# Performance work log

Hardware: AMD Instinct MI355X
Metric: run time of the kernel (lower is better)

## Reference

```python
"""Hybrid bidirectional encoder trunk (Hymba-style parallel head groups) applied to two request groups with shared weights.

Inputs:
  x_prompt (BATCH, SEQ, D_MODEL), x_sample (DEC_BATCH, DEC_SEQ, D_MODEL), plus per-layer weights stacked on a leading DEPTH axis.
Outputs:
  (y_prompt (BATCH, SEQ, D_MODEL), y_sample (DEC_BATCH, DEC_SEQ, D_MODEL)).

Per layer (pre-RMSNorm, plain residual adds):
  h += 1/2 * SwiGLU_1(rms(h))
  h += W_out [ branch_rms(attn) | branch_rms(fourier) | branch_rms(conv) ],
       all three branches read slices of ONE combined input projection of rms(h)
  h += 1/2 * SwiGLU_2(rms(h))
16 learned meta tokens are prepended before layer 0 and dropped after the final RMSNorm.
"""
import math
import jax, jax.numpy as jnp
from jax import lax

D_MODEL = 1024
BATCH = 16
SEQ = 2048
DEPTH = 4
DEC_BATCH = 4
DEC_SEQ = 4096

N_META = 16
D_MIX = D_MODEL
HEAD_DIM = 64
N_Q_HEADS = 8
N_KV_HEADS = 2
Q_PER_KV = N_Q_HEADS // N_KV_HEADS
D_ATTN = N_Q_HEADS * HEAD_DIM
D_KV = N_KV_HEADS * HEAD_DIM
WINDOW = 128
BLOCK = 128
D_FOURIER = D_MIX // 4
FOURIER_GROUP = 64
N_FOURIER_GROUPS = D_FOURIER // FOURIER_GROUP
D_CONV = D_MIX - D_ATTN - D_FOURIER
CONV_WIDTH = 31
D_IN = D_ATTN + 2 * D_KV + D_FOURIER + 2 * D_CONV
D_FF = ((8 * D_MODEL // 3 + 127) // 128) * 128
EPS = 1e-6
NEG = -1e30


def rms_norm(x, g):
    xf = x.astype(jnp.float32)
    y = xf * lax.rsqrt(jnp.mean(xf * xf, axis=-1, keepdims=True) + EPS)
    return (y * g.astype(jnp.float32)).astype(x.dtype)


def swiglu(x, w_gate, w_up, w_down):
    return (jax.nn.silu(x @ w_gate) * (x @ w_up)) @ w_down


def alibi_slopes():
    i = jnp.arange(1, N_Q_HEADS + 1, dtype=jnp.float32)
    return jnp.exp2(-8.0 * i / N_Q_HEADS)


def windowed_gqa(q, k, v, sink):
    """q: (B, L, Hq, dh); k, v: (B, L, Hkv, dh); L = N_META + S. Returns (B, L, Hq*dh).
    Each query sees: the 16 meta keys (global, no distance penalty), keys with |t-s| <= WINDOW
    (ALiBi penalty), and a per-head sink logit. Banded blocks of BLOCK queries vs 3*BLOCK keys;
    the meta tokens sit at the end of a leading partial block so real-token blocks keep their boundaries."""
    B, L = q.shape[0], q.shape[1]
    lead = BLOCK - N_META
    nb = (L - N_META) // BLOCK + 1
    scale = 1.0 / math.sqrt(HEAD_DIM)
    qb = jnp.pad(q, ((0, 0), (lead, 0), (0, 0), (0, 0))).reshape(B, nb, BLOCK, N_KV_HEADS, Q_PER_KV, HEAD_DIM)

    def band(t):
        tp = jnp.pad(t, ((0, 0), (BLOCK + lead, BLOCK), (0, 0), (0, 0))).reshape(B, nb + 2, BLOCK, N_KV_HEADS, HEAD_DIM)
        return jnp.concatenate([tp[:, :-2], tp[:, 1:-1], tp[:, 2:]], axis=2)

    kb, vb = band(k), band(v)
    km, vm = k[:, :N_META], v[:, :N_META]

    qpos = (jnp.arange(nb * BLOCK) - lead).reshape(nb, BLOCK)
    kpos = jnp.arange(nb)[:, None] * BLOCK + jnp.arange(3 * BLOCK)[None, :] - BLOCK - lead
    dist = jnp.abs(qpos[:, :, None] - kpos[:, None, :])
    kvalid = (kpos >= N_META) & (kpos < L)
    valid = (dist <= WINDOW) & kvalid[:, None, :]
    slopes = alibi_slopes()
    bias = jnp.where(valid[:, None], -slopes[None, :, None, None] * dist[:, None].astype(jnp.float32), NEG)
    bias = bias.reshape(nb, N_KV_HEADS, Q_PER_KV, BLOCK, 3 * BLOCK)

    s_band = jnp.einsum('bnqhgd,bnkhd->bnhgqk', qb, kb).astype(jnp.float32) * scale + bias
    s_meta = jnp.einsum('bnqhgd,bmhd->bnhgqm', qb, km).astype(jnp.float32) * scale
    s_sink = jnp.broadcast_to(sink.astype(jnp.float32).reshape(1, 1, N_KV_HEADS, Q_PER_KV, 1, 1),
                              s_meta.shape[:-1] + (1,))
    p = jax.nn.softmax(jnp.concatenate([s_meta, s_band, s_sink], axis=-1), axis=-1)
    p_meta = p[..., :N_META].astype(v.dtype)
    p_band = p[..., N_META:N_META + 3 * BLOCK].astype(v.dtype)
    o = (jnp.einsum('bnhgqm,bmhd->bnqhgd', p_meta, vm)
         + jnp.einsum('bnhgqk,bnkhd->bnqhgd', p_band, vb))
    return o.reshape(B, nb * BLOCK, D_ATTN)[:, lead:]


def fourier_mix(u):
    """u: (B, L, D_FOURIER). Real part of the orthonormal 2-D DFT over (positions, channels) per 64-channel group."""
    B, L, _ = u.shape
    ug = u.reshape(B, L, N_FOURIER_GROUPS, FOURIER_GROUP).astype(jnp.float32)
    f = jnp.fft.fft2(ug, axes=(1, 3), norm="ortho").real
    return f.reshape(B, L, D_FOURIER).astype(u.dtype)


def conv_module(a, gate, w_dw, b_dw, ln_g, ln_b):
    """Conformer conv module body: GLU -> centred depthwise conv (31) -> LayerNorm over channels -> swish.
    a, gate: (B, L, D_CONV). The final pointwise projection is the conv slice of the shared output projection."""
    u = a * jax.nn.sigmoid(gate)
    y = lax.conv_general_dilated(u, w_dw[:, None, :], window_strides=(1,),
                                 padding=[(CONV_WIDTH // 2, CONV_WIDTH // 2)],
                                 dimension_numbers=('NWC', 'WIO', 'NWC'),
                                 feature_group_count=D_CONV) + b_dw
    yf = y.astype(jnp.float32)
    mu = jnp.mean(yf, axis=-1, keepdims=True)
    var = jnp.mean(jnp.square(yf - mu), axis=-1, keepdims=True)
    yn = (yf - mu) * lax.rsqrt(var + EPS) * ln_g.astype(jnp.float32) + ln_b.astype(jnp.float32)
    return jax.nn.silu(yn).astype(a.dtype)


def hybrid_mixer(h, w_in, w_dw, b_dw, ln_g, ln_b, sink, g_branch, w_out):
    B, L, _ = h.shape
    z = h @ w_in
    c1 = D_ATTN
    c2 = c1 + D_KV
    c3 = c2 + D_KV
    c4 = c3 + D_FOURIER
    c5 = c4 + D_CONV
    q, k, v, uf, ua, ug = jnp.split(z, [c1, c2, c3, c4, c5], axis=-1)
    o_attn = windowed_gqa(q.reshape(B, L, N_Q_HEADS, HEAD_DIM),
                          k.reshape(B, L, N_KV_HEADS, HEAD_DIM),
                          v.reshape(B, L, N_KV_HEADS, HEAD_DIM), sink)
    o_four = fourier_mix(uf)
    o_conv = conv_module(ua, ug, w_dw, b_dw, ln_g, ln_b)
    o = jnp.concatenate([
        rms_norm(o_attn, g_branch[:D_ATTN]),
        rms_norm(o_four, g_branch[D_ATTN:D_ATTN + D_FOURIER]),
        rms_norm(o_conv, g_branch[D_ATTN + D_FOURIER:]),
    ], axis=-1)
    return o @ w_out


def encoder_trunk(x, meta_tokens, ffn1_norm, ffn1_w_gate, ffn1_w_up, ffn1_w_down,
                  mix_norm, w_in, conv_w_dw, conv_b_dw, conv_ln_g, conv_ln_b, attn_sink,
                  branch_norm, w_out, ffn2_norm, ffn2_w_gate, ffn2_w_up, ffn2_w_down, final_norm):
    B = x.shape[0]
    meta = jnp.broadcast_to(meta_tokens.astype(x.dtype)[None], (B, N_META, D_MODEL))
    h = jnp.concatenate([meta, x], axis=1)
    for l in range(DEPTH):
        h = h + 0.5 * swiglu(rms_norm(h, ffn1_norm[l]), ffn1_w_gate[l], ffn1_w_up[l], ffn1_w_down[l])
        h = h + hybrid_mixer(rms_norm(h, mix_norm[l]), w_in[l], conv_w_dw[l], conv_b_dw[l],
                             conv_ln_g[l], conv_ln_b[l], attn_sink[l], branch_norm[l], w_out[l])
        h = h + 0.5 * swiglu(rms_norm(h, ffn2_norm[l]), ffn2_w_gate[l], ffn2_w_up[l], ffn2_w_down[l])
    return rms_norm(h, final_norm)[:, N_META:]


def setup_inputs(seed: int = 0) -> dict:
    key = jax.random.key(seed)
    ks = jax.random.split(key, 24)
    f32 = jnp.float32

    def nrm(k, shape, scale):
        return jax.random.normal(k, shape, f32) * scale

    def gain(k, shape):
        return 1.0 + 0.02 * jax.random.normal(k, shape, f32)

    return {
        "x_prompt": nrm(ks[0], (BATCH, SEQ, D_MODEL), 1.0),
        "x_sample": nrm(ks[1], (DEC_BATCH, DEC_SEQ, D_MODEL), 1.0),
        "meta_tokens": nrm(ks[2], (N_META, D_MODEL), 1.0),
        "ffn1_norm": gain(ks[3], (DEPTH, D_MODEL)),
        "ffn1_w_gate": nrm(ks[4], (DEPTH, D_MODEL, D_FF), D_MODEL ** -0.5),
        "ffn1_w_up": nrm(ks[5], (DEPTH, D_MODEL, D_FF), D_MODEL ** -0.5),
        "ffn1_w_down": nrm(ks[6], (DEPTH, D_FF, D_MODEL), D_FF ** -0.5),
        "mix_norm": gain(ks[7], (DEPTH, D_MODEL)),
        "w_in": nrm(ks[8], (DEPTH, D_MODEL, D_IN), D_MODEL ** -0.5),
        "conv_w_dw": nrm(ks[9], (DEPTH, CONV_WIDTH, D_CONV), CONV_WIDTH ** -0.5),
        "conv_b_dw": nrm(ks[10], (DEPTH, D_CONV), 0.01),
        "conv_ln_g": gain(ks[11], (DEPTH, D_CONV)),
        "conv_ln_b": nrm(ks[12], (DEPTH, D_CONV), 0.01),
        "attn_sink": nrm(ks[13], (DEPTH, N_Q_HEADS), 0.5),
        "branch_norm": gain(ks[14], (DEPTH, D_MIX)),
        "w_out": nrm(ks[15], (DEPTH, D_MIX, D_MODEL), D_MIX ** -0.5),
        "ffn2_norm": gain(ks[16], (DEPTH, D_MODEL)),
        "ffn2_w_gate": nrm(ks[17], (DEPTH, D_MODEL, D_FF), D_MODEL ** -0.5),
        "ffn2_w_up": nrm(ks[18], (DEPTH, D_MODEL, D_FF), D_MODEL ** -0.5),
        "ffn2_w_down": nrm(ks[19], (DEPTH, D_FF, D_MODEL), D_FF ** -0.5),
        "final_norm": gain(ks[20], (D_MODEL,)),
    }


def reference(x_prompt, x_sample, meta_tokens, ffn1_norm, ffn1_w_gate, ffn1_w_up, ffn1_w_down,
              mix_norm, w_in, conv_w_dw, conv_b_dw, conv_ln_g, conv_ln_b, attn_sink,
              branch_norm, w_out, ffn2_norm, ffn2_w_gate, ffn2_w_up, ffn2_w_down, final_norm):
    y_prompt = encoder_trunk(x_prompt, meta_tokens, ffn1_norm, ffn1_w_gate, ffn1_w_up, ffn1_w_down,
                             mix_norm, w_in, conv_w_dw, conv_b_dw, conv_ln_g, conv_ln_b, attn_sink,
                             branch_norm, w_out, ffn2_norm, ffn2_w_gate, ffn2_w_up, ffn2_w_down, final_norm)
    y_sample = encoder_trunk(x_sample, meta_tokens, ffn1_norm, ffn1_w_gate, ffn1_w_up, ffn1_w_down,
                             mix_norm, w_in, conv_w_dw, conv_b_dw, conv_ln_g, conv_ln_b, attn_sink,
                             branch_norm, w_out, ffn2_norm, ffn2_w_gate, ffn2_w_up, ffn2_w_down, final_norm)
    return (y_prompt, y_sample)
```

## Files before the change

### kernel.hip

```cpp
#include <hip/hip_runtime.h>
#include <hip/hip_cooperative_groups.h>
#include <cstdint>
#include <cstdio>
namespace cg = cooperative_groups;

#define LAS __attribute__((address_space(3)))
typedef unsigned short bf16_t;
typedef short bf16x8 __attribute__((ext_vector_type(8)));
typedef short s16x4 __attribute__((ext_vector_type(4)));
typedef float f32x4 __attribute__((ext_vector_type(4)));
typedef unsigned u32x4 __attribute__((ext_vector_type(4)));
typedef unsigned u32x2 __attribute__((ext_vector_type(2)));

constexpr int D = 1024, DFF = 2816, DEPTH = 4;
constexpr int LP = 2064, LS = 4112, NBP = 16, NBS = 4, NMETA = 16, SEQP = 2048, SEQS = 4096;
constexpr int TP = NBP * LP;
constexpr int TS = NBS * LS;
constexpr int T = TP + TS;
constexpr int MP = 49664;
constexpr int DZ = 1280;
constexpr int DIN = 1536;
constexpr int KP_P = 4224, KP_S = 8320;
constexpr int MT_P = 2304, MT_S = 4352;
constexpr int LDB_P = 2 * LP, LDB_S = 2 * LS;
constexpr float EPS = 1e-6f;

constexpr size_t WS_H = 0;
constexpr size_t WS_ACT = WS_H + (size_t)MP * D * 4;
constexpr size_t WS_Z = WS_ACT;
constexpr size_t WS_O = WS_Z + (size_t)MP * DZ * 2;
constexpr size_t WS_PQ = WS_O + (size_t)MP * D * 2;
constexpr size_t WS_PQ_S = WS_PQ + (size_t)NBP * 256 * LDB_P * 2;
constexpr size_t WS_PQ_END = WS_PQ_S + (size_t)NBS * 256 * LDB_S * 2;
constexpr size_t WS_TAIL = WS_ACT + (size_t)MP * DFF * 2;
static_assert(WS_PQ_END <= WS_TAIL, "PQ overlay");
constexpr size_t WS_GUARD = WS_TAIL;
constexpr size_t WS_SS = WS_GUARD + 4096;
constexpr size_t WS_WG1 = WS_SS + (size_t)13 * MP * 8;
constexpr size_t WS_WD1 = WS_WG1 + (size_t)2 * DFF * D * 2;
constexpr size_t WS_WIN = WS_WD1 + (size_t)D * DFF * 2;
constexpr size_t WS_WPQ = WS_WIN + (size_t)DZ * D * 2;
constexpr size_t WS_WOUT = WS_WPQ + (size_t)512 * D * 2;
constexpr size_t WS_WG2 = WS_WOUT + (size_t)D * D * 2;
constexpr size_t WS_WD2 = WS_WG2 + (size_t)2 * DFF * D * 2;
constexpr size_t WS_END = WS_WD2 + (size_t)D * DFF * 2;
static_assert(WS_END <= (size_t)512 * 1024 * 1024, "workspace");
constexpr size_t DO_HB = 0;
constexpr size_t DO_TABP = DO_HB + (size_t)MP * D * 2;
constexpr size_t DO_TABS = DO_TABP + (size_t)MT_P * KP_P * 2;
constexpr size_t DO_END = DO_TABS + (size_t)MT_S * KP_S * 2;
static_assert(DO_END <= (size_t)(NBP * SEQP + NBS * SEQS) * D * 4, "d_out scratch");

constexpr int LDS_BYTES = 147456;
constexpr int NWAVES = 8;

__device__ __forceinline__ unsigned cvt_pk_bf16(float lo, float hi) { unsigned r; asm volatile("v_cvt_pk_bf16_f32 %0, %1, %2" : "=v"(r) : "v"(lo), "v"(hi)); return r; }
__device__ __forceinline__ unsigned f2bf(float f) { unsigned u = __builtin_bit_cast(unsigned, f); return (u + 0x7fffu + ((u >> 16) & 1u)) >> 16; }
__device__ __forceinline__ unsigned pk2(float lo, float hi) { return f2bf(lo) | (f2bf(hi) << 16); }
__device__ __forceinline__ float bf_lo(unsigned w) { return __builtin_bit_cast(float, w << 16); }
__device__ __forceinline__ float bf_hi(unsigned w) { return __builtin_bit_cast(float, w & 0xffff0000u); }
__device__ __forceinline__ float wave_sum(float v) {
#pragma unroll
    for (int o = 1; o < 64; o <<= 1) v += __shfl_xor(v, o);
    return v;
}
typedef unsigned long long u64;
typedef u64 u64x2 __attribute__((ext_vector_type(2)));
__device__ __forceinline__ float rs1024f(float ss) { return __builtin_amdgcn_rsqf(ss * (1.0f / 1024.0f) + EPS); }
__device__ __forceinline__ float rs1024(u64 ss) { return __builtin_amdgcn_rsqf((float)ss * (1.0f / (16777216.0f * 1024.0f)) + EPS); }
__device__ __forceinline__ u64 ss_fix(float q) { return (u64)(q * 16777216.0f); }
#define LDS_WAIT() asm volatile("s_waitcnt lgkmcnt(0)" ::: "memory")

namespace pg8 {
constexpr int BM = 256, BK = 64, HALF = 128, HTB = HALF * BK * 2, STAGE_BYTES = 8 * HTB, NXCD = 8, WGM = 8;
__host__ __device__ __forceinline__ int lds_byte(int r, int c) { const int st = (r >> 4) * 2 + (c >> 5), rr = r & 15, cc = c & 31, ob = rr * 64 + cc * 2; return st * 1024 + (ob ^ (((ob >> 9) & 1) << 5)); }
__host__ __device__ __forceinline__ void stage_rc(int b, int& R, int& C) { const int st = b / 1024, sb = b % 1024, swz = sb ^ (((sb >> 9) & 1) << 5); R = (st >> 1) * 16 + swz / 64; C = (st & 1) * 32 + (swz % 64) / 2; }
__host__ __device__ __forceinline__ int perm32(int rho) { const int n = rho >> 4, i = rho & 15; return 8 * (i >> 2) + 4 * n + (i & 3); }

struct Unit { int pm, pn; };
struct Gemm { const bf16_t* A; const bf16_t* Bt; int lda, ldb, K; };

struct StaticOrder {
    int nM, nN, nwg, G, c;
    __device__ void init(int M, int N, int G_, int c_) { nM = M / BM; nN = N / BM; nwg = nM * nN; G = G_; c = c_; }
    __device__ bool next(int i, Unit& u) const {
        const long L = (long)i * G + c; if (L >= nwg) return false;
        int wgid = (int)L; { const int q = nwg / NXCD, r = nwg % NXCD, xcd = wgid % NXCD, off = wgid / NXCD; wgid = (xcd < r ? xcd * (q + 1) : r * (q + 1) + (xcd - r) * q) + off; }
        const int nig = WGM * nN, gid = wgid / nig, fm = gid * WGM, gsz = (nM - fm) < WGM ? (nM - fm) : WGM;
        u.pm = fm + ((wgid % nig) % gsz); u.pn = (wgid % nig) / gsz; return true;
    }
};

template <class Epi, bool ALIGN_EPI>
__device__ __forceinline__ void gemm_phase(LAS unsigned char* lds, const Gemm g, const StaticOrder& S, const Epi& E) {
    int tid_ = threadIdx.x; asm volatile("" : "+v"(tid_));
    const int tid = tid_, wid = __builtin_amdgcn_readfirstlane(tid >> 6), lane = tid & 63, wr = wid >> 2, wc = wid & 3, fr = lane & 15, fq = lane >> 4;
    const int nt = g.K / BK;
// ... 94 lines not shown
#pragma unroll
        for (int ai = 0; ai < 2; ++ai)
#pragma unroll
            for (int m = 0; m < 4; ++m) {
                const int row = row0 + ai * 128 + m * 16; const float r = rs1024(ss[row]);
                const f32x4 g0 = acc[ai][0][m][0] * r, g1 = acc[ai][0][m][1] * r, u0 = acc[ai][1][m][0] * r, u1 = acc[ai][1][m][1] * r;
                u32x4 w;
                w.x = cvt_pk_bf16(silu_mul(g0[0], u0[0]), silu_mul(g0[1], u0[1])); w.y = cvt_pk_bf16(silu_mul(g0[2], u0[2]), silu_mul(g0[3], u0[3]));
                w.z = cvt_pk_bf16(silu_mul(g1[0], u1[0]), silu_mul(g1[1], u1[1])); w.w = cvt_pk_bf16(silu_mul(g1[2], u1[2]), silu_mul(g1[3], u1[3]));
                *(u32x4*)(act + (size_t)row * DFF + col0) = w;
            }
    }
};
struct EpiDown {
    static constexpr bool PERM = true, AFTER_DRAIN = false;
    float* H; bf16_t* HB; u64* ssn; float alpha;
    __device__ __forceinline__ void operator()(const f32x4 (&acc)[2][2][4][2], const pg8::Unit& u, int wr, int wc, int fr, int fq) const {
        const int row0 = u.pm * 256 + wr * 64 + fr, col0 = u.pn * 256 + wc * 32 + 8 * fq;
#pragma unroll
        for (int ai = 0; ai < 2; ++ai)
#pragma unroll
            for (int m = 0; m < 4; ++m) {
                const int row = row0 + ai * 128 + m * 16; float* hp = H + (size_t)row * D + col0; bf16_t* bp = HB + (size_t)row * D + col0;
                float q = 0.f;
#pragma unroll
                for (int bj = 0; bj < 2; ++bj) {
                    f32x4 a0 = *(const f32x4*)(hp + bj * 128), a1 = *(const f32x4*)(hp + bj * 128 + 4);
                    a0 = a0 + acc[ai][bj][m][0] * alpha; a1 = a1 + acc[ai][bj][m][1] * alpha;
                    *(f32x4*)(hp + bj * 128) = a0; *(f32x4*)(hp + bj * 128 + 4) = a1;
                    q += (a0[0] * a0[0] + a0[1] * a0[1]) + (a0[2] * a0[2] + a0[3] * a0[3]) + (a1[0] * a1[0] + a1[1] * a1[1]) + (a1[2] * a1[2] + a1[3] * a1[3]);
                    u32x4 w; w.x = cvt_pk_bf16(a0[0], a0[1]); w.y = cvt_pk_bf16(a0[2], a0[3]); w.z = cvt_pk_bf16(a1[0], a1[1]); w.w = cvt_pk_bf16(a1[2], a1[3]);
                    *(u32x4*)(bp + bj * 128) = w;
                }
                q += __shfl_xor(q, 16); q += __shfl_xor(q, 32);
                if (fq == 0) atomicAdd(ssn + row, ss_fix(q));
                asm volatile("" ::: "memory");
            }
    }
};
struct EpiZ {
    static constexpr bool PERM = true, AFTER_DRAIN = false;
    bf16_t* Z; const u64* ss;
    __device__ __forceinline__ void operator()(const f32x4 (&acc)[2][2][4][2], const pg8::Unit& u, int wr, int wc, int fr, int fq) const {
        const int row0 = u.pm * 256 + wr * 64 + fr, col0 = u.pn * 256 + wc * 32 + 8 * fq;
#pragma unroll
        for (int ai = 0; ai < 2; ++ai)
#pragma unroll
            for (int m = 0; m < 4; ++m) {
                const int row = row0 + ai * 128 + m * 16; const float r = rs1024(ss[row]); bf16_t* zp = Z + (size_t)row * DZ + col0;
#pragma unroll
                for (int bj = 0; bj < 2; ++bj) {
                    const f32x4 a0 = acc[ai][bj][m][0] * r, a1 = acc[ai][bj][m][1] * r;
                    u32x4 w; w.x = cvt_pk_bf16(a0[0], a0[1]); w.y = cvt_pk_bf16(a0[2], a0[3]); w.z = cvt_pk_bf16(a1[0], a1[1]); w.w = cvt_pk_bf16(a1[2], a1[3]);
                    *(u32x4*)(zp + bj * 128) = w;
                }
            }
    }
};
struct EpiPQ {
    static constexpr bool PERM = true, AFTER_DRAIN = false;
    bf16_t* PQP; bf16_t* PQS; const u64* ss;
    __device__ __forceinline__ void operator()(const f32x4 (&acc)[2][2][4][2], const pg8::Unit& u, int wr, int wc, int fr, int fq) const {
        const int ch0 = wr * 64 + fr;
#pragma unroll
        for (int bj = 0; bj < 2; ++bj) {
            const int tok = u.pn * 256 + bj * 128 + wc * 32 + 8 * fq;
            if (tok < T) {
// ... 2 lines not shown
                else { const int tt = tok - TP, b = tt / LS, s = tt - b * LS; base = PQS + (size_t)b * 256 * LDB_S + u.pm * LS + s; L2 = LDB_S; }
                f32x4 r0, r1;
#pragma unroll
                for (int j = 0; j < 2; ++j) { const u64x2 sa = *(const u64x2*)(ss + tok + 2 * j), sb2 = *(const u64x2*)(ss + tok + 4 + 2 * j);
                    r0[2 * j] = rs1024(sa[0]); r0[2 * j + 1] = rs1024(sa[1]); r1[2 * j] = rs1024(sb2[0]); r1[2 * j + 1] = rs1024(sb2[1]); }
#pragma unroll
                for (int ai = 0; ai < 2; ++ai)
#pragma unroll
                    for (int m = 0; m < 4; ++m) {
                        const int c = ch0 + ai * 128 + m * 16;
                        const f32x4 a0 = acc[ai][bj][m][0] * r0, a1 = acc[ai][bj][m][1] * r1;
                        u32x4 w; w.x = cvt_pk_bf16(a0[0], a0[1]); w.y = cvt_pk_bf16(a0[2], a0[3]); w.z = cvt_pk_bf16(a1[0], a1[1]); w.w = cvt_pk_bf16(a1[2], a1[3]);
                        *(u32x4*)(base + (size_t)c * L2) = w;
                    }
            }
        }
    }
};
struct EpiDFT {
    static constexpr bool PERM = true, AFTER_DRAIN = true;
    bf16_t* O; int L, rowoff;
    __device__ __forceinline__ void operator()(const f32x4 (&)[2][2][4][2], const pg8::Unit&, int, int, int, int) const {}
    __device__ __forceinline__ void fused(const f32x4 (&acc)[2][2][4][2], const pg8::Unit& u, int wr, int wc, int fr, int fq, LAS unsigned char* lds) const {
        LAS float* P = (LAS float*)lds;
#pragma unroll
        for (int ai = 0; ai < 2; ++ai)
#pragma unroll
            for (int m = 0; m < 4; ++m) {
                float q = 0.f;
#pragma unroll
                for (int bj = 0; bj < 2; ++bj)
#pragma unroll
                    for (int n = 0; n < 2; ++n) { const f32x4 x = acc[ai][bj][m][n]; q += (x[0] * x[0] + x[1] * x[1]) + (x[2] * x[2] + x[3] * x[3]); }
                q += __shfl_xor(q, 16); q += __shfl_xor(q, 32);
                if (fq == 0) P[(ai * 128 + wr * 64 + m * 16 + fr) * 4 + wc] = q;
            }
        LDS_WAIT(); __builtin_amdgcn_s_barrier(); asm volatile("" ::: "memory");
#pragma unroll
        for (int ai = 0; ai < 2; ++ai)
#pragma unroll
            for (int m = 0; m < 4; ++m) {
                const int rl = ai * 128 + wr * 64 + m * 16 + fr; const f32x4 pp = *(const LAS f32x4*)(P + rl * 4);
                const float rinv = __builtin_amdgcn_rsqf(((pp[0] + pp[1]) + (pp[2] + pp[3])) * (1.0f / 256.0f) + EPS);
                const int t = u.pm * 256 + rl;
                if (t < L) {
                    bf16_t* op = O + (size_t)(rowoff + u.pn * L + t) * D + 512 + wc * 32 + 8 * fq;
#pragma unroll
                    for (int bj = 0; bj < 2; ++bj) {
                        const f32x4 a0 = acc[ai][bj][m][0] * rinv, a1 = acc[ai][bj][m][1] * rinv;
                        u32x4 w; w.x = cvt_pk_bf16(a0[0], a0[1]); w.y = cvt_pk_bf16(a0[2], a0[3]); w.z = cvt_pk_bf16(a1[0], a1[1]); w.w = cvt_pk_bf16(a1[2], a1[3]);
                        *(u32x4*)(op + bj * 128) = w;
                    }
                }
            }
        LDS_WAIT(); __builtin_amdgcn_s_barrier(); asm volatile("" ::: "memory");
    }
};

__device__ __forceinline__ void tr_item(const float* W, int ldw, int k0, int nc0, const float* gain, bf16_t* WT, int ldo, int drow0, LAS float* scr, int lane) {
#pragma unroll 8
    for (int i = 0; i < 32; ++i) { const int kk = 2 * i + (lane >> 5); const float gsc = gain ? gain[k0 + kk] : 1.0f;
        scr[kk * 33 + (lane & 31)] = W[(size_t)(k0 + kk) * ldw + nc0 + (lane & 31)] * gsc; }
    LDS_WAIT(); asm volatile("" ::: "memory");
    const int c = lane & 7;
#pragma unroll
    for (int j = 0; j < 4; ++j) { const int n = (lane >> 3) + 8 * j; const LAS float* s = scr + (8 * c) * 33 + n;
        u32x4 o; o.x = pk2(s[0 * 33], s[1 * 33]); o.y = pk2(s[2 * 33], s[3 * 33]); o.z = pk2(s[4 * 33], s[5 * 33]); o.w = pk2(s[6 * 33], s[7 * 33]);
// ... 12 lines not shown
#pragma unroll 8
        for (int c = 0; c < 64; ++c) { const float v = scr[c * 65 + lane]; aP += v * tab[idx]; aQ += v * tab[64 + idx]; idx = (idx + cp) & 63; }
        WPQ[(size_t)(64 * G + cp) * D + k0 + lane] = (bf16_t)f2bf(aP);
        WPQ[(size_t)(256 + 64 * G + cp) * D + k0 + lane] = (bf16_t)f2bf(aQ);
    }
    LDS_WAIT(); asm volatile("" ::: "memory");
}
struct WPtrs { const float *n1, *g1, *u1, *d1, *nm, *win, *nb, *wout, *n2, *g2, *u2, *d2; };
constexpr int IT_GATE = 16 * 88, IT_DOWN = 44 * 32, IT_WIN = 16 * 40, IT_WPQ = 256, IT_WOUT = 16 * 32;
constexpr int IT_SETA = 2 * IT_GATE + IT_DOWN + IT_WIN + IT_WPQ;
constexpr int IT_SETB = IT_WOUT + 2 * IT_GATE + IT_DOWN;
__device__ __forceinline__ void gate_item(const float* Wsrc, const float* gain, bf16_t* WG, int r, int upsel, LAS float* scr, int lane) {
    const int kb = r / 88, nb = r % 88, n = 32 * nb;
    tr_item(Wsrc, DFF, 64 * kb, n, gain, WG, D, 256 * (n >> 7) + (n & 127) + 128 * upsel, scr, lane);
}
__device__ __forceinline__ void wconv_setA(const WPtrs& w, unsigned char* ws, int it, LAS float* scr, int lane) {
    int r = it;
    if (r < IT_GATE) { gate_item(w.g1, w.n1, (bf16_t*)(ws + WS_WG1), r, 0, scr, lane); return; } r -= IT_GATE;
    if (r < IT_GATE) { gate_item(w.u1, w.n1, (bf16_t*)(ws + WS_WG1), r, 1, scr, lane); return; } r -= IT_GATE;
    if (r < IT_DOWN) { const int kb = r >> 5, nb = r & 31; tr_item(w.d1, D, 64 * kb, 32 * nb, nullptr, (bf16_t*)(ws + WS_WD1), DFF, 32 * nb, scr, lane); return; } r -= IT_DOWN;
    if (r < IT_WIN) { const int kb = r / 40, nb = r % 40; const int sc = nb < 24 ? 32 * nb : 1024 + 32 * (nb - 24);
        tr_item(w.win, DIN, 64 * kb, sc, w.nm, (bf16_t*)(ws + WS_WIN), D, 32 * nb, scr, lane); return; } r -= IT_WIN;
    wpq_item(w.win, w.nm, (bf16_t*)(ws + WS_WPQ), r, scr, lane);
}
__device__ __forceinline__ void wconv_setB(const WPtrs& w, unsigned char* ws, int it, LAS float* scr, int lane) {
    int r = it;
    if (r < IT_WOUT) { const int kb = r >> 5, nb = r & 31; tr_item(w.wout, D, 64 * kb, 32 * nb, w.nb, (bf16_t*)(ws + WS_WOUT), D, 32 * nb, scr, lane); return; } r -= IT_WOUT;
    if (r < IT_GATE) { gate_item(w.g2, w.n2, (bf16_t*)(ws + WS_WG2), r, 0, scr, lane); return; } r -= IT_GATE;
    if (r < IT_GATE) { gate_item(w.u2, w.n2, (bf16_t*)(ws + WS_WG2), r, 1, scr, lane); return; } r -= IT_GATE;
    { const int kb = r >> 5, nb = r & 31; tr_item(w.d2, D, 64 * kb, 32 * nb, nullptr, (bf16_t*)(ws + WS_WD2), DFF, 32 * nb, scr, lane); }
}

constexpr int AT_KS = 272, AT_VS = 144, AT_KB = 64 * AT_KS  , AT_STAGE = AT_KB + 128 * AT_VS  , AT_RED = 2 * AT_STAGE, AT_QSP = AT_RED + 2048;
static_assert(AT_QSP + 8 * 8192 <= LDS_BYTES, "attention LDS");
__device__ __forceinline__ void attn_unit(LAS unsigned char* lds, const bf16_t* Z, bf16_t* O, const float* sink_l, int b, int qt, int tid) {
    const int lane = tid & 63, h = __builtin_amdgcn_readfirstlane(tid >> 6), g = lane >> 4, lq = lane & 15, kvh = h >> 2;
    int L, row0; if (b < NBP) { L = LP; row0 = b * LP; } else { L = LS; row0 = TP + (b - NBP) * LS; }
    const int t0 = qt * 64, s0 = t0 - 128;
    const float LOG2E = 1.4426950408889634f;
    const float slope2 = exp2f(-(float)(h + 1)) * LOG2E, sink2 = sink_l[h] * LOG2E, sc2 = 0.125f * LOG2E;
    LAS unsigned char* qsp = lds + AT_QSP + h * 8192 + lane * 16;
#pragma unroll
    for (int qi = 0; qi < 4; ++qi) { int t = t0 + 16 * qi + lq; t = t < L ? t : L - 1; const bf16_t* qp = Z + (size_t)(row0 + t) * DZ + h * 64 + 8 * g;
        *(LAS bf16x8*)(qsp + (2 * qi) * 1024) = *(const bf16x8*)qp; *(LAS bf16x8*)(qsp + (2 * qi + 1) * 1024) = *(const bf16x8*)(qp + 32); }
    float mrun[4], lsum[4]; f32x4 Oa[4][4];
#pragma unroll
    for (int qi = 0; qi < 4; ++qi) { mrun[qi] = sink2; lsum[qi] = (g == 0) ? 1.0f : 0.0f;
#pragma unroll
        for (int dt = 0; dt < 4; ++dt) Oa[qi][dt] = (f32x4){0.f, 0.f, 0.f, 0.f}; }
    int jlo = (81 - t0 + 63) >> 6; if (jlo < 0) jlo = 0;
    int jhi = ((L + 128 - t0 + 63) >> 6) - 1; if (jhi > 4) jhi = 4;
    const int nch = 1 + (jhi - jlo + 1);
    const int slot_s = tid & 63, c8a = tid >> 6;
    u32x4 kreg[2], vreg[2];
#define AT_LOAD(ci) do { int sp = ((ci) == 0) ? slot_s : (s0 + 64 * (jlo + (ci) - 1) + slot_s); sp = sp < 0 ? 0 : (sp > L - 1 ? L - 1 : sp); \
        const bf16_t* rp = Z + (size_t)(row0 + sp) * DZ + 512; \
        kreg[0] = *(const u32x4*)(rp + c8a * 8); kreg[1] = *(const u32x4*)(rp + (c8a + 8) * 8); \
        vreg[0] = *(const u32x4*)(rp + 128 + c8a * 8); vreg[1] = *(const u32x4*)(rp + 128 + (c8a + 8) * 8); } while (0)
#define AT_STORE(st) do { LAS unsigned char* kb_ = lds + (st) * AT_STAGE; LAS unsigned char* vb_ = kb_ + AT_KB; \
        *(LAS u32x4*)(kb_ + slot_s * AT_KS + c8a * 16) = kreg[0]; *(LAS u32x4*)(kb_ + slot_s * AT_KS + (c8a + 8) * 16) = kreg[1]; \
        _Pragma("unroll") for (int i_ = 0; i_ < 2; ++i_) { const int dr_ = (c8a + 8 * i_) * 8; \
            _Pragma("unroll") for (int e_ = 0; e_ < 4; ++e_) { const unsigned w_ = vreg[i_][e_]; \
                *(LAS unsigned short*)(vb_ + (dr_ + 2 * e_) * AT_VS + slot_s * 2) = (unsigned short)(w_ & 0xffffu); \
                *(LAS unsigned short*)(vb_ + (dr_ + 2 * e_ + 1) * AT_VS + slot_s * 2) = (unsigned short)(w_ >> 16); } } } while (0)
    AT_LOAD(0); AT_STORE(0);
    __syncthreads();
    for (int it = 0; it < nch; ++it) {
        const bool more = (it + 1 < nch);
        if (more) AT_LOAD(it + 1);
        const LAS unsigned char* kb = lds + (it & 1) * AT_STAGE; const LAS unsigned char* vb = kb + AT_KB;
        const bool is_meta = (it == 0);
        const int sb = s0 + 64 * (jlo + it - 1);
#pragma unroll
        for (int qi = 0; qi < 4; ++qi) {
            __builtin_amdgcn_sched_barrier(0);
            f32x4 S[4];
            const bf16x8 q0f = *(const LAS bf16x8*)(qsp + (2 * qi) * 1024), q1f = *(const LAS bf16x8*)(qsp + (2 * qi + 1) * 1024);
#pragma unroll
            for (int kt = 0; kt < 4; ++kt) {
                const bf16x8 k0 = *(const LAS bf16x8*)(kb + (16 * kt + lq) * AT_KS + (kvh * 64 + 8 * g) * 2);
                const bf16x8 k1 = *(const LAS bf16x8*)(kb + (16 * kt + lq) * AT_KS + (kvh * 64 + 32 + 8 * g) * 2);
                f32x4 z = (f32x4){0.f, 0.f, 0.f, 0.f};
                z = __builtin_amdgcn_mfma_f32_16x16x32_bf16(k0, q0f, z, 0, 0, 0);
                S[kt] = __builtin_amdgcn_mfma_f32_16x16x32_bf16(k1, q1f, z, 0, 0, 0);
            }
            bf16x8 Pb[2];
            {
                const int tq = t0 + 16 * qi + lq;
                float mx = -1e30f;
#pragma unroll
                for (int kt = 0; kt < 4; ++kt)
#pragma unroll
                    for (int jj = 0; jj < 4; ++jj) {
                        const int slot = 16 * kt + 4 * g + jj; float x;
                        if (is_meta) { x = (slot < 16) ? S[kt][jj] * sc2 : -1e30f; }
                        else { const int s = sb + slot; int ad = tq - s; ad = ad < 0 ? -ad : ad; const bool valid = (ad <= 128) && (s >= NMETA) && (s < L);
                            x = valid ? (S[kt][jj] * sc2 - slope2 * (float)ad) : -1e30f; }
                        S[kt][jj] = x; mx = fmaxf(mx, x);
                    }
                mx = fmaxf(mx, __shfl_xor(mx, 16)); mx = fmaxf(mx, __shfl_xor(mx, 32));
                const float mnew = fmaxf(mrun[qi], mx), alpha = __builtin_amdgcn_exp2f(mrun[qi] - mnew); mrun[qi] = mnew;
                float ps = 0.f;
#pragma unroll
                for (int kt = 0; kt < 4; ++kt)
#pragma unroll
                    for (int jj = 0; jj < 4; ++jj) { const float p = __builtin_amdgcn_exp2f(S[kt][jj] - mnew); S[kt][jj] = p; ps += p; }
                lsum[qi] = lsum[qi] * alpha + ps;
#pragma unroll
                for (int dt = 0; dt < 4; ++dt) Oa[qi][dt] = Oa[qi][dt] * alpha;
#pragma unroll
                for (int i = 0; i < 2; ++i) {
                    u32x4 w; w.x = cvt_pk_bf16(S[2 * i][0], S[2 * i][1]); w.y = cvt_pk_bf16(S[2 * i][2], S[2 * i][3]);
                    w.z = cvt_pk_bf16(S[2 * i + 1][0], S[2 * i + 1][1]); w.w = cvt_pk_bf16(S[2 * i + 1][2], S[2 * i + 1][3]);
                    Pb[i] = __builtin_bit_cast(bf16x8, w);
                }
            }
            __builtin_amdgcn_sched_barrier(0);
#pragma unroll
            for (int i = 0; i < 2; ++i)
#pragma unroll
                for (int dt = 0; dt < 4; ++dt) {
                    const LAS unsigned char* vp = vb + (kvh * 64 + 16 * dt + lq) * AT_VS + (32 * i + 4 * g) * 2;
                    const s16x4 v0 = *(const LAS s16x4*)vp, v1 = *(const LAS s16x4*)(vp + 32);
                    const bf16x8 vf = (bf16x8){v0[0], v0[1], v0[2], v0[3], v1[0], v1[1], v1[2], v1[3]};
                    Oa[qi][dt] = __builtin_amdgcn_mfma_f32_16x16x32_bf16(vf, Pb[i], Oa[qi][dt], 0, 0, 0);
                }
        }
        if (more) AT_STORE((it + 1) & 1);
        __syncthreads();
    }
#undef AT_LOAD
#undef AT_STORE
    LAS float* red = (LAS float*)(lds + AT_RED);
#pragma unroll
    for (int qi = 0; qi < 4; ++qi) {
        float l = lsum[qi]; l += __shfl_xor(l, 16); l += __shfl_xor(l, 32);
        const float inv = 1.0f / l; float q = 0.f;
#pragma unroll
        for (int dt = 0; dt < 4; ++dt) { Oa[qi][dt] = Oa[qi][dt] * inv; const f32x4 x = Oa[qi][dt]; q += (x[0] * x[0] + x[1] * x[1]) + (x[2] * x[2] + x[3] * x[3]); }
        q += __shfl_xor(q, 16); q += __shfl_xor(q, 32);
        if (g == 0) red[h * 64 + 16 * qi + lq] = q;
    }
    __syncthreads();
#pragma unroll
    for (int qi = 0; qi < 4; ++qi) {
        float tot = 0.f;
#pragma unroll
        for (int hh = 0; hh < 8; ++hh) tot += red[hh * 64 + 16 * qi + lq];
        const float rinv = __builtin_amdgcn_rsqf(tot * (1.0f / 512.0f) + EPS);
        const int t = t0 + 16 * qi + lq;
        if (t < L) {
            bf16_t* op = O + (size_t)(row0 + t) * D + h * 64 + 4 * g;
#pragma unroll
            for (int dt = 0; dt < 4; ++dt) { const f32x4 x = Oa[qi][dt] * rinv; u32x2 w; w.x = cvt_pk_bf16(x[0], x[1]); w.y = cvt_pk_bf16(x[2], x[3]); *(u32x2*)(op + 16 * dt) = w; }
        }
    }
}

__device__ __forceinline__ void conv_unit(LAS unsigned char* lds, const bf16_t* Z, bf16_t* O, const float (&w)[31], float bias, const f32x4 lng, const f32x4 lnb, int b, int qt, int tid) {
    LAS float* U = (LAS float*)lds;
    int L, row0; if (b < NBP) { L = LP; row0 = b * LP; } else { L = LS; row0 = TP + (b - NBP) * LS; }
    const int t0 = qt * 64;
    for (int p = tid; p < 94 * 32; p += 512) {
        const int tt = p >> 5, c8 = p & 31, s = t0 - 15 + tt;
        f32x4 o0 = (f32x4){0.f, 0.f, 0.f, 0.f}, o1 = o0;
        if (s >= 0 && s < L) {
            const bf16_t* rp = Z + (size_t)(row0 + s) * DZ + 768 + c8 * 8;
            const u32x4 a = *(const u32x4*)rp, gg = *(const u32x4*)(rp + 256);
#pragma unroll
            for (int e = 0; e < 4; ++e) {
                const float a_lo = bf_lo(a[e]), a_hi = bf_hi(a[e]), g_lo = bf_lo(gg[e]), g_hi = bf_hi(gg[e]);
                const float v_lo = a_lo * __builtin_amdgcn_rcpf(1.0f + __expf(-g_lo)), v_hi = a_hi * __builtin_amdgcn_rcpf(1.0f + __expf(-g_hi));
                if (e < 2) { o0[2 * e] = v_lo; o0[2 * e + 1] = v_hi; } else { o1[2 * (e - 2)] = v_lo; o1[2 * (e - 2) + 1] = v_hi; }
// ... 4 lines not shown
    __syncthreads();
    const int c = tid & 255, half = tid >> 8;
    float y[32];
#pragma unroll
    for (int grp = 0; grp < 4; ++grp) {
        const int base = 32 * half + 8 * grp; float in[38];
#pragma unroll
        for (int i = 0; i < 38; ++i) in[i] = U[(base + i) * 256 + c];
#pragma unroll
        for (int o = 0; o < 8; ++o) { float a = bias;
#pragma unroll
            for (int j = 0; j < 31; ++j) a += w[j] * in[o + j];
            y[grp * 8 + o] = a; }
    }
    __syncthreads();
#pragma unroll
    for (int i = 0; i < 32; ++i) U[(32 * half + i) * 256 + c] = y[i];
    __syncthreads();
    const int lane = tid & 63, wv = tid >> 6;
    for (int k = 0; k < 8; ++k) {
        const int tl = 8 * wv + k, s = t0 + tl;
        f32x4 v = *(const LAS f32x4*)(U + tl * 256 + 4 * lane);
        const float mu = wave_sum((v[0] + v[1]) + (v[2] + v[3])) * (1.0f / 256.0f);
        v = v - mu;
        const float var = wave_sum((v[0] * v[0] + v[1] * v[1]) + (v[2] * v[2] + v[3] * v[3])) * (1.0f / 256.0f);
        const float rstd = __builtin_amdgcn_rsqf(var + EPS);
        f32x4 yn = v * rstd * lng + lnb;
#pragma unroll
        for (int e = 0; e < 4; ++e) yn[e] = yn[e] * __builtin_amdgcn_rcpf(1.0f + __expf(-yn[e]));
        const float ssq = wave_sum((yn[0] * yn[0] + yn[1] * yn[1]) + (yn[2] * yn[2] + yn[3] * yn[3]));
        const float rinv = __builtin_amdgcn_rsqf(ssq * (1.0f / 256.0f) + EPS);
        if (s < L) { u32x2 wq; wq.x = cvt_pk_bf16(yn[0] * rinv, yn[1] * rinv); wq.y = cvt_pk_bf16(yn[2] * rinv, yn[3] * rinv);
            *(u32x2*)(O + (size_t)(row0 + s) * D + 768 + 4 * lane) = wq; }
    }
    __syncthreads();
}

struct Args { const float* in[21]; float* out; unsigned char* ws; };
constexpr int N_ATT_UNITS = NBP * 33 + NBS * 65;
__device__ __forceinline__ void unit_decode(int u, int& b, int& qt) { if (u < NBP * 33) { b = u / 33; qt = u - b * 33; } else { const int r = u - NBP * 33; b = NBP + r / 65; qt = r - (r / 65) * 65; } }

typedef const __attribute__((address_space(4))) Args* ArgsP;
#define PHASE_BEGIN \
    ArgsP ap = ap0; asm volatile("" : "+s"(ap)); \
    int tid = threadIdx.x; asm volatile("" : "+v"(tid)); \
    const int lane = tid & 63, wave = __builtin_amdgcn_readfirstlane(tid >> 6); \
    const int G = gridDim.x, bid = blockIdx.x, gw = bid * NWAVES + wave, NGW = G * NWAVES; \
    unsigned char* ws = ap->ws; unsigned char* dob = (unsigned char*)ap->out; \
    (void)lane; (void)gw; (void)NGW; (void)ws; (void)dob;
#define P_H ((float*)(ws + WS_H))
#define P_HB ((bf16_t*)(dob + DO_HB))
#define P_ACT ((bf16_t*)(ws + WS_ACT))
#define P_Z ((bf16_t*)(ws + WS_Z))
#define P_O ((bf16_t*)(ws + WS_O))
#define P_PQP ((bf16_t*)(ws + WS_PQ))
#define P_PQS ((bf16_t*)(ws + WS_PQ_S))
#define P_SS(i) ((u64*)(ws + WS_SS) + (size_t)(i) * MP)
#define GRID_SYNC() do { __syncthreads(); grid.sync(); } while (0)

__global__ void __launch_bounds__(512, 2) mega_fwd(Args a_unused) {
    extern __shared__ __attribute__((aligned(16))) unsigned char lds_raw[];
    cg::grid_group grid = cg::this_grid();
    LAS unsigned char* lds = (LAS unsigned char*)lds_raw;
    const ArgsP ap0 = (ArgsP)__builtin_amdgcn_kernarg_segment_ptr();

    {
        PHASE_BEGIN
        u64* SS = P_SS(0); float* H = P_H; bf16_t* HB = P_HB;
        LAS float* scr = (LAS float*)(lds + wave * 18432);
        { const size_t n4 = (size_t)12 * MP / 2; f32x4* p = (f32x4*)(SS + MP);
          for (size_t i = (size_t)bid * 512 + tid; i < n4; i += (size_t)G * 512) p[i] = (f32x4){0.f, 0.f, 0.f, 0.f};
          if (bid == 0) for (int i = tid; i < 1024; i += 512) ((unsigned*)(ws + WS_GUARD))[i] = 0u; }
        { const float* xp = ap->in[0]; const float* xs = ap->in[1]; const float* meta = ap->in[2];
        for (int row = gw; row < MP; row += NGW) {
            f32x4 v[4]; float s = 0.f;
            if (row < T) {
                int b, sq; const float* xb;
                if (row < TP) { b = row / LP; sq = row - b * LP; xb = xp + (size_t)b * SEQP * D; } else { const int r = row - TP; b = r / LS; sq = r - b * LS; xb = xs + (size_t)b * SEQS * D; }
                const float* src = sq < NMETA ? meta + (size_t)sq * D : xb + (size_t)(sq - NMETA) * D;
#pragma unroll
                for (int j = 0; j < 4; ++j) { v[j] = *(const f32x4*)(src + 256 * j + 4 * lane); s += (v[j][0] * v[j][0] + v[j][1] * v[j][1]) + (v[j][2] * v[j][2] + v[j][3] * v[j][3]); }
            } else {
#pragma unroll
                for (int j = 0; j < 4; ++j) v[j] = (f32x4){0.f, 0.f, 0.f, 0.f};
            }
            s = wave_sum(s);
#pragma unroll
            for (int j = 0; j < 4; ++j) { *(f32x4*)(H + (size_t)row * D + 256 * j + 4 * lane) = v[j];
                u32x2 w; w.x = cvt_pk_bf16(v[j][0], v[j][1]); w.y = cvt_pk_bf16(v[j][2], v[j][3]); *(u32x2*)(HB + (size_t)row * D + 256 * j + 4 * lane) = w; }
            if (lane == 0) SS[row] = ss_fix(s);
        } }
        {
            bf16_t* TABP = (bf16_t*)(dob + DO_TABP); bf16_t* TABS = (bf16_t*)(dob + DO_TABS);
            const int NP_P = MT_P * (KP_P / 8), NP_S = MT_S * (KP_S / 8);
            for (int p = bid * 512 + tid; p < NP_P + NP_S; p += G * 512) {
                int L, t, k0; bf16_t* dst; float nrm, invL;
                if (p < NP_P) { L = LP; t = p / (KP_P / 8); k0 = (p - t * (KP_P / 8)) * 8; dst = TABP + (size_t)t * KP_P + k0; nrm = 0.00275140752f  ; invL = 1.0f / 2064.0f; }
                else { const int q = p - NP_P; L = LS; t = q / (KP_S / 8); k0 = (q - t * (KP_S / 8)) * 8; dst = TABS + (size_t)t * KP_S + k0; nrm = 0.00194931588f  ; invL = 1.0f / 4112.0f; }
                float vv[8];
                if (t >= L || k0 >= 2 * L) {
#pragma unroll
                    for (int i = 0; i < 8; ++i) vv[i] = 0.f;
                } else {
                    const bool is_sin = k0 >= L; const int kk0 = is_sin ? k0 - L : k0;
                    int mm = (int)(((long long)t * kk0) % L);
#pragma unroll
                    for (int i = 0; i < 8; ++i) { const float fr = (float)mm * invL;
                        vv[i] = is_sin ? -__builtin_amdgcn_sinf(fr) * nrm : __builtin_amdgcn_cosf(fr) * nrm;
                        mm += t; if (mm >= L) mm -= L; }
                }
                u32x4 w; w.x = pk2(vv[0], vv[1]); w.y = pk2(vv[2], vv[3]); w.z = pk2(vv[4], vv[5]); w.w = pk2(vv[6], vv[7]);
                *(u32x4*)dst = w;
            }
        }
        { WPtrs w; w.n1 = ap->in[3]; w.g1 = ap->in[4]; w.u1 = ap->in[5]; w.d1 = ap->in[6]; w.nm = ap->in[7]; w.win = ap->in[8];
          w.nb = nullptr; w.wout = nullptr; w.n2 = nullptr; w.g2 = nullptr; w.u2 = nullptr; w.d2 = nullptr;
          for (int it = gw; it < IT_SETA; it += NGW) wconv_setA(w, ws, it, scr, lane); }
    }
    GRID_SYNC();

#pragma unroll 1
    for (int l = 0; l < DEPTH; ++l) {
        { PHASE_BEGIN
          pg8::Gemm g{P_HB, (const bf16_t*)(ws + WS_WG1), D, D, D}; pg8::StaticOrder S; S.init(MP, 2 * DFF, G, bid);
          EpiSwiGLU E{P_ACT, P_SS(3 * l)}; pg8::gemm_phase<EpiSwiGLU, true>(lds, g, S, E); }
        GRID_SYNC();
        { PHASE_BEGIN
          pg8::Gemm g{P_ACT, (const bf16_t*)(ws + WS_WD1), DFF, DFF, DFF}; pg8::StaticOrder S; S.init(MP, D, G, bid);
          EpiDown E{P_H, P_HB, P_SS(3 * l + 1), 0.5f}; pg8::gemm_phase<EpiDown, true>(lds, g, S, E); }
        GRID_SYNC();
        { PHASE_BEGIN
          pg8::Gemm g{P_HB, (const bf16_t*)(ws + WS_WIN), D, D, D}; pg8::StaticOrder S; S.init(MP, DZ, G, bid);
          EpiZ E{P_Z, P_SS(3 * l + 1)}; pg8::gemm_phase<EpiZ, true>(lds, g, S, E); }
        __syncthreads();
        { PHASE_BEGIN
          pg8::Gemm g{(const bf16_t*)(ws + WS_WPQ), P_HB, D, D, D}; pg8::StaticOrder S; S.init(512, MP, G, bid);
          EpiPQ E{P_PQP, P_PQS, P_SS(3 * l + 1)}; pg8::gemm_phase<EpiPQ, true>(lds, g, S, E); }
        GRID_SYNC();
#ifndef SKIP_ATT
        { PHASE_BEGIN
          const float* sink_l = ap->in[13] + l * 8; const bf16_t* Z = P_Z; bf16_t* O = P_O;
          for (int u = bid; u < N_ATT_UNITS; u += G) { int b, qt; unit_decode(u, b, qt); attn_unit(lds, Z, O, sink_l, b, qt, tid); }
        }
        __syncthreads();
#endif
#ifndef SKIP_CONV
        { PHASE_BEGIN
          const bf16_t* Z = P_Z; bf16_t* O = P_O;
          const int c = tid & 255; float w[31];
          const float* wdw = ap->in[9] + (size_t)l * 31 * 256;
#pragma unroll
          for (int j = 0; j < 31; ++j) w[j] = wdw[j * 256 + c];
// ... 38 lines not shown
    }
    {
        PHASE_BEGIN
        const float* fn = ap->in[20]; const float* H = P_H; float* outp = ap->out;
        f32x4 gn[4];
#pragma unroll
        for (int j = 0; j < 4; ++j) gn[j] = *(const f32x4*)(fn + 256 * j + 4 * lane);
        const int NR = NBP * SEQP + NBS * SEQS;
        for (int r = gw; r < NR; r += NGW) {
            int row;
            if (r < NBP * SEQP) { const int b = r / SEQP, s = r - b * SEQP; row = b * LP + NMETA + s; } else { const int q = r - NBP * SEQP, b = q / SEQS, s = q - b * SEQS; row = TP + b * LS + NMETA + s; }
            f32x4 v[4]; float s2 = 0.f;
#pragma unroll
            for (int j = 0; j < 4; ++j) { v[j] = *(const f32x4*)(H + (size_t)row * D + 256 * j + 4 * lane); s2 += (v[j][0] * v[j][0] + v[j][1] * v[j][1]) + (v[j][2] * v[j][2] + v[j][3] * v[j][3]); }
            const float rr = rs1024f(wave_sum(s2));
#pragma unroll
            for (int j = 0; j < 4; ++j) *(f32x4*)(outp + (size_t)r * D + 256 * j + 4 * lane) = v[j] * rr * gn[j];
        }
    }
}

extern "C" void kernel_launch(void* const* d_in, const int* in_sizes, int n_in, void* d_out, int out_size, void* d_ws, size_t ws_size, hipStream_t stream) {
    static int grid = 0;
    if (grid == 0) {
        int dev = 0, cus = 0, per_cu = 0;
        (void)hipGetDevice(&dev);
        (void)hipDeviceGetAttribute(&cus, hipDeviceAttributeMultiprocessorCount, dev);
        (void)hipFuncSetAttribute((const void*)mega_fwd, hipFuncAttributeMaxDynamicSharedMemorySize, LDS_BYTES);
        (void)hipOccupancyMaxActiveBlocksPerMultiprocessor(&per_cu, (const void*)mega_fwd, 512, LDS_BYTES);
        if (per_cu < 1) per_cu = 1;
        grid = cus * 1;
        if (ws_size < WS_END) { fprintf(stderr, "kernel_launch: workspace too small: %zu < %zu\n", ws_size, (size_t)WS_END); }
    }
    Args a{};
    for (int i = 0; i < 21; ++i) a.in[i] = (const float*)d_in[i];
    a.out = (float*)d_out; a.ws = (unsigned char*)d_ws;
    void* args[] = {&a};
    hipError_t e = hipLaunchCooperativeKernel((const void*)mega_fwd, dim3(grid), dim3(512), args, LDS_BYTES, stream);
    if (e != hipSuccess) fprintf(stderr, "cooperative launch failed: %s (grid %d)\n", hipGetErrorString(e), grid);
}
```

Before: 11.44 ms.

## Replace cooperative grid.sync with hierarchical per-XCD barrier and permlane reductions

Replaces the cooperative-groups grid barrier between phases with a custom two-level barrier. Workgroups first synchronise within their XCD, then one leader per XCD meets at a global counter. This is meant to cut cross-die atomic traffic and the latency of the many grid syncs in the persistent megakernel. It also swaps the cross-16/32-lane shuffle reductions for permlane16/32 swap instructions. The change adds a memset of the barrier region per launch and spin loops with timeouts, which carries risks to correctness and ordering.

```diff
diff --git a/kernel.hip b/kernel.hip
--- a/kernel.hip
+++ b/kernel.hip
@@ -44,14 +44,17 @@
 constexpr size_t WS_WG2 = WS_WOUT + (size_t)D * D * 2;
 constexpr size_t WS_WD2 = WS_WG2 + (size_t)2 * DFF * D * 2;
 constexpr size_t WS_END = WS_WD2 + (size_t)D * DFF * 2;
-static_assert(WS_END <= (size_t)512 * 1024 * 1024, "workspace");
+constexpr size_t WS_BAR = (WS_END + 4095) & ~(size_t)4095;
+constexpr size_t WS_BAR_BYTES = 16384;
+static_assert(WS_BAR + WS_BAR_BYTES <= (size_t)512 * 1024 * 1024, "workspace");
 constexpr size_t DO_HB = 0;
 constexpr size_t DO_TABP = DO_HB + (size_t)MP * D * 2;
 constexpr size_t DO_TABS = DO_TABP + (size_t)MT_P * KP_P * 2;
 constexpr size_t DO_END = DO_TABS + (size_t)MT_S * KP_S * 2;
 static_assert(DO_END <= (size_t)(NBP * SEQP + NBS * SEQS) * D * 4, "d_out scratch");
 
-constexpr int LDS_BYTES = 147456;
+constexpr int LDS_MISC = 147456;
+constexpr int LDS_BYTES = 147456 + 256;
 constexpr int NWAVES = 8;
 
 __device__ __forceinline__ unsigned cvt_pk_bf16(float lo, float hi) { unsigned r; asm volatile("v_cvt_pk_bf16_f32 %0, %1, %2" : "=v"(r) : "v"(lo), "v"(hi)); return r; }
@@ -59,10 +62,15 @@
 __device__ __forceinline__ unsigned pk2(float lo, float hi) { return f2bf(lo) | (f2bf(hi) << 16); }
 __device__ __forceinline__ float bf_lo(unsigned w) { return __builtin_bit_cast(float, w << 16); }
 __device__ __forceinline__ float bf_hi(unsigned w) { return __builtin_bit_cast(float, w & 0xffff0000u); }
+__device__ __forceinline__ float xsum16(float v) { const unsigned u = __builtin_bit_cast(unsigned, v); auto r = __builtin_amdgcn_permlane16_swap(u, u, false, false); return __builtin_bit_cast(float, (unsigned)r[0]) + __builtin_bit_cast(float, (unsigned)r[1]); }
+__device__ __forceinline__ float xsum32(float v) { const unsigned u = __builtin_bit_cast(unsigned, v); auto r = __builtin_amdgcn_permlane32_swap(u, u, false, false); return __builtin_bit_cast(float, (unsigned)r[0]) + __builtin_bit_cast(float, (unsigned)r[1]); }
+__device__ __forceinline__ float xmax16(float v) { const unsigned u = __builtin_bit_cast(unsigned, v); auto r = __builtin_amdgcn_permlane16_swap(u, u, false, false); return fmaxf(__builtin_bit_cast(float, (unsigned)r[0]), __builtin_bit_cast(float, (unsigned)r[1])); }
+__device__ __forceinline__ float xmax32(float v) { const unsigned u = __builtin_bit_cast(unsigned, v); auto r = __builtin_amdgcn_permlane32_swap(u, u, false, false); return fmaxf(__builtin_bit_cast(float, (unsigned)r[0]), __builtin_bit_cast(float, (unsigned)r[1])); }
+__device__ __forceinline__ float xsum_q(float v) { return xsum32(xsum16(v)); }
 __device__ __forceinline__ float wave_sum(float v) {
 #pragma unroll
-    for (int o = 1; o < 64; o <<= 1) v += __shfl_xor(v, o);
-    return v;
+    for (int o = 1; o < 16; o <<= 1) v += __shfl_xor(v, o);
+    return xsum_q(v);
 }
 typedef unsigned long long u64;
 typedef u64 u64x2 __attribute__((ext_vector_type(2)));
@@ -223,7 +231,7 @@
                     u32x4 w; w.x = cvt_pk_bf16(a0[0], a0[1]); w.y = cvt_pk_bf16(a0[2], a0[3]); w.z = cvt_pk_bf16(a1[0], a1[1]); w.w = cvt_pk_bf16(a1[2], a1[3]);
                     *(u32x4*)(bp + bj * 128) = w;
                 }
-                q += __shfl_xor(q, 16); q += __shfl_xor(q, 32);
+                q = xsum_q(q);
                 if (fq == 0) atomicAdd(ssn + row, ss_fix(q));
                 asm volatile("" ::: "memory");
             }
@@ -292,7 +300,7 @@
                 for (int bj = 0; bj < 2; ++bj)
 #pragma unroll
                     for (int n = 0; n < 2; ++n) { const f32x4 x = acc[ai][bj][m][n]; q += (x[0] * x[0] + x[1] * x[1]) + (x[2] * x[2] + x[3] * x[3]); }
-                q += __shfl_xor(q, 16); q += __shfl_xor(q, 32);
+                q = xsum_q(q);
                 if (fq == 0) P[(ai * 128 + wr * 64 + m * 16 + fr) * 4 + wc] = q;
             }
         LDS_WAIT(); __builtin_amdgcn_s_barrier(); asm volatile("" ::: "memory");
@@ -371,7 +379,7 @@
 }
 
 constexpr int AT_KS = 272, AT_VS = 144, AT_KB = 64 * AT_KS  , AT_STAGE = AT_KB + 128 * AT_VS  , AT_RED = 2 * AT_STAGE, AT_QSP = AT_RED + 2048;
-static_assert(AT_QSP + 8 * 8192 <= LDS_BYTES, "attention LDS");
+static_assert(AT_QSP + 8 * 8192 <= LDS_MISC, "attention LDS");
 __device__ __forceinline__ void attn_unit(LAS unsigned char* lds, const bf16_t* Z, bf16_t* O, const float* sink_l, int b, int qt, int tid) {
     const int lane = tid & 63, h = __builtin_amdgcn_readfirstlane(tid >> 6), g = lane >> 4, lq = lane & 15, kvh = h >> 2;
     int L, row0; if (b < NBP) { L = LP; row0 = b * LP; } else { L = LS; row0 = TP + (b - NBP) * LS; }
@@ -437,7 +445,7 @@
                             x = valid ? (S[kt][jj] * sc2 - slope2 * (float)ad) : -1e30f; }
                         S[kt][jj] = x; mx = fmaxf(mx, x);
                     }
-                mx = fmaxf(mx, __shfl_xor(mx, 16)); mx = fmaxf(mx, __shfl_xor(mx, 32));
+                mx = xmax32(xmax16(mx));
                 const float mnew = fmaxf(mrun[qi], mx), alpha = __builtin_amdgcn_exp2f(mrun[qi] - mnew); mrun[qi] = mnew;
                 float ps = 0.f;
 #pragma unroll
@@ -473,11 +481,11 @@
     LAS float* red = (LAS float*)(lds + AT_RED);
 #pragma unroll
     for (int qi = 0; qi < 4; ++qi) {
-        float l = lsum[qi]; l += __shfl_xor(l, 16); l += __shfl_xor(l, 32);
+        const float l = xsum_q(lsum[qi]);
         const float inv = 1.0f / l; float q = 0.f;
 #pragma unroll
         for (int dt = 0; dt < 4; ++dt) { Oa[qi][dt] = Oa[qi][dt] * inv; const f32x4 x = Oa[qi][dt]; q += (x[0] * x[0] + x[1] * x[1]) + (x[2] * x[2] + x[3] * x[3]); }
-        q += __shfl_xor(q, 16); q += __shfl_xor(q, 32);
+        q = xsum_q(q);
         if (g == 0) red[h * 64 + 16 * qi + lq] = q;
     }
     __syncthreads();
@@ -548,6 +556,61 @@
         const float rinv = __builtin_amdgcn_rsqf(ssq * (1.0f / 256.0f) + EPS);
         if (s < L) { u32x2 wq; wq.x = cvt_pk_bf16(yn[0] * rinv, yn[1] * rinv); wq.y = cvt_pk_bf16(yn[2] * rinv, yn[3] * rinv);
             *(u32x2*)(O + (size_t)(row0 + s) * D + 768 + 4 * lane) = wq; }
+    }
+    __syncthreads();
+}
+
+
+#define XB_TMO      128
+#define XB_XCNT(j)  (256  + 64 * (j))
+#define XB_XSUB(j)  (1280 + 64 * (j))
+#define XB_XGEN(j)  (2304 + 64 * (j))
+#define XB_TOP      3328
+#define XB_TOPGEN   3392
+#define XB_SPIN_CAP (1u << 20)
+__device__ __forceinline__ unsigned xb_ld(unsigned* p)              { return __hip_atomic_load(p, __ATOMIC_RELAXED, __HIP_MEMORY_SCOPE_AGENT); }
+__device__ __forceinline__ unsigned xb_add(unsigned* p, unsigned v) { return __hip_atomic_fetch_add(p, v, __ATOMIC_RELAXED, __HIP_MEMORY_SCOPE_AGENT); }
+__device__ __forceinline__ unsigned xb_xcc_id() { return (unsigned)__builtin_amdgcn_s_getreg((3 << 11) | 20) & 0xFu; }
+#define XB_SPIN(cond, bar) do { unsigned _sp = 0; while (cond) { __builtin_amdgcn_s_sleep(1); \
+    if ((++_sp & 255u) == 0u) { if (xb_ld(&(bar)[XB_TMO])) break; if (_sp > XB_SPIN_CAP) { atomicAdd(&(bar)[XB_TMO], 1u); break; } } } } while (0)
+__device__ __forceinline__ void xcd_barrier_complete(unsigned* bar, unsigned x, unsigned& nloc, unsigned& nx) {
+    const unsigned G = gridDim.x * gridDim.y * gridDim.z;
+    unsigned sum, cnt, mine, sp = 0u;
+    for (;;) {
+        sum = 0u; cnt = 0u; mine = 0u;
+#pragma unroll
+        for (unsigned j = 0; j < 16; ++j) { const unsigned c = xb_ld(&bar[XB_XCNT(j)]); sum += c; cnt += (c > 0u) ? 1u : 0u; mine = (j == x) ? c : mine; }
+        if (sum == G) break;
+        __builtin_amdgcn_s_sleep(1);
+        if ((++sp & 255u) == 0u) { if (xb_ld(&bar[XB_TMO])) break; if (sp > XB_SPIN_CAP) { atomicAdd(&bar[XB_TMO], 1u); break; } }
+    }
+    nloc = mine > 0u ? mine : 1u; nx = cnt > 0u ? cnt : 1u;
+}
+__device__ __forceinline__ void xcd_barrier(unsigned* bar, volatile LAS unsigned* st) {
+    asm volatile("s_waitcnt vmcnt(0)" ::: "memory");
+    __syncthreads();
+    if (threadIdx.x == 0) {
+        const unsigned x = xb_xcc_id();
+        __builtin_amdgcn_s_waitcnt(0);
+        unsigned nloc = st[0], nx = st[1];
+        if (nloc == 0u) { xcd_barrier_complete(bar, x, nloc, nx); st[0] = nloc; st[1] = nx; }
+        const unsigned old = xb_add(&bar[XB_XSUB(x)], 1u);
+        const unsigned gen = old / nloc;
+        if (old + 1u == (gen + 1u) * nloc) {
+            __builtin_amdgcn_fence(__ATOMIC_RELEASE, "agent");
+            asm volatile("s_waitcnt vmcnt(0)" ::: "memory");
+            const unsigned og = xb_add(&bar[XB_TOP], 1u);
+            const unsigned tg = og / nx;
+            if (og + 1u == (tg + 1u) * nx) xb_add(&bar[XB_TOPGEN], 1u);
+            else XB_SPIN(xb_ld(&bar[XB_TOPGEN]) == tg, bar);
+            __builtin_amdgcn_fence(__ATOMIC_ACQUIRE, "agent");
+            xb_add(&bar[XB_XGEN(x)], 1u);
+            asm volatile("s_waitcnt vmcnt(0)" ::: "memory");
+        } else {
+            XB_SPIN(xb_ld(&bar[XB_XGEN(x)]) == gen, bar);
+            __builtin_amdgcn_fence(__ATOMIC_ACQUIRE, "agent");
+            asm volatile("s_waitcnt vmcnt(0)" ::: "memory");
+        }
     }
     __syncthreads();
 }
@@ -572,13 +635,15 @@
 #define P_PQP ((bf16_t*)(ws + WS_PQ))
 #define P_PQS ((bf16_t*)(ws + WS_PQ_S))
 #define P_SS(i) ((u64*)(ws + WS_SS) + (size_t)(i) * MP)
-#define GRID_SYNC() do { __syncthreads(); grid.sync(); } while (0)
+#define GRID_SYNC() do { ArgsP ap_ = ap0; asm volatile("" : "+s"(ap_)); xcd_barrier((unsigned*)(ap_->ws + WS_BAR), (volatile LAS unsigned*)(lds + LDS_MISC)); } while (0)
 
 __global__ void __launch_bounds__(512, 2) mega_fwd(Args a_unused) {
     extern __shared__ __attribute__((aligned(16))) unsigned char lds_raw[];
     cg::grid_group grid = cg::this_grid();
     LAS unsigned char* lds = (LAS unsigned char*)lds_raw;
     const ArgsP ap0 = (ArgsP)__builtin_amdgcn_kernarg_segment_ptr();
+    if (threadIdx.x < 2) ((volatile LAS unsigned*)(lds + LDS_MISC))[threadIdx.x] = 0u;
+    if (threadIdx.x == 0) (void)xb_add((unsigned*)(ap0->ws + WS_BAR) + XB_XCNT(xb_xcc_id()), 1u);
 
     {
         PHASE_BEGIN
@@ -633,7 +698,7 @@
           w.nb = nullptr; w.wout = nullptr; w.n2 = nullptr; w.g2 = nullptr; w.u2 = nullptr; w.d2 = nullptr;
           for (int it = gw; it < IT_SETA; it += NGW) wconv_setA(w, ws, it, scr, lane); }
     }
-    GRID_SYNC();
+    __syncthreads(); grid.sync();
 
 #pragma unroll 1
     for (int l = 0; l < DEPTH; ++l) {
@@ -738,6 +803,7 @@
         grid = cus * 1;
         if (ws_size < WS_END) { fprintf(stderr, "kernel_launch: workspace too small: %zu < %zu\n", ws_size, (size_t)WS_END); }
     }
+    (void)hipMemsetAsync((char*)d_ws + WS_BAR, 0, WS_BAR_BYTES, stream);
     Args a{};
     for (int i = 0; i < 21; ++i) a.in[i] = (const float*)d_in[i];
     a.out = (float*)d_out; a.ws = (unsigned char*)d_ws;
```

Result: faster. 11.09 ms (-3.0%).
